# Performance work log

Measured on AMD Instinct MI355X. Metric: run time of the kernel, lower is better.

The kernel has to match this reference:

```python
import math
import jax, jax.numpy as jnp
from jax import lax

D_MODEL = 1024
BATCH = 4
SEQ = 4096
DEPTH = 2

CHUNK = 64
EPS = 1e-6
D_MIX = D_MODEL
CONV_K = 4

SSD_HEADS = 8
SSD_HEAD_DIM = 64
SSD_DIM = SSD_HEADS * SSD_HEAD_DIM
SSD_GROUPS = 2
SSD_STATE = 128
SSD_CONV_DIM = SSD_DIM + 2 * SSD_GROUPS * SSD_STATE

ATT_HEADS = 4
ATT_KV_HEADS = 2
ATT_HEAD_DIM = 64
ATT_DIM = ATT_HEADS * ATT_HEAD_DIM
ATT_KV_DIM = ATT_KV_HEADS * ATT_HEAD_DIM
WINDOW = 128
WIN_CHUNKS = WINDOW // CHUNK

GDN_HEADS = 4
GDN_HEAD_K = 64
GDN_HEAD_V = 64
GDN_KDIM = GDN_HEADS * GDN_HEAD_K
GDN_DIM = GDN_HEADS * GDN_HEAD_V
GDN_CONV_DIM = 2 * GDN_KDIM + GDN_DIM

FF = ((8 * D_MODEL // 3 + 255) // 256) * 256

IN_SIZES = (ATT_DIM, ATT_KV_DIM, ATT_KV_DIM,
            SSD_DIM, SSD_CONV_DIM, SSD_HEADS,
            GDN_CONV_DIM, GDN_DIM, GDN_HEADS, GDN_HEADS)
IN_COLS = sum(IN_SIZES)


def _offsets(sizes):
    out, acc = [], 0
    for s in sizes[:-1]:
        acc += s
        out.append(acc)
    return out


def rmsnorm(x, w):
    xf = x.astype(jnp.float32)
    y = xf * lax.rsqrt(jnp.mean(xf * xf, axis=-1, keepdims=True) + EPS)
    return (y * w.astype(jnp.float32)).astype(x.dtype)


def l2norm(x):
    return x * lax.rsqrt(jnp.sum(x * x, axis=-1, keepdims=True) + EPS)


def causal_dwconv(x, w, b=None):
    k = w.shape[0]
    t = x.shape[1]
    xp = jnp.pad(x, ((0, 0), (k - 1, 0), (0, 0)))
    y = xp[:, 0:t] * w[0]
    for i in range(1, k):
        y = y + xp[:, i:i + t] * w[i]
    if b is not None:
        y = y + b
    return y


def alibi_slopes(n):
    return 2.0 ** (-8.0 * jnp.arange(1, n + 1, dtype=jnp.float32) / n)


def lower_exp_diff(cs):
    n = cs.shape[-1]
    tril = jnp.tril(jnp.ones((n, n), dtype=bool))
    diff = cs[..., :, None] - cs[..., None, :]
    return jnp.where(tril, jnp.exp(jnp.where(tril, diff, 0.0)), 0.0)


def swa_sink_alibi(q, k, v, sinks):
    bsz, t = q.shape[0], q.shape[1]
    nc = t // CHUNK
    grp = ATT_HEADS // ATT_KV_HEADS
    band = (WIN_CHUNKS + 1) * CHUNK
    qc = q.reshape(bsz, nc, CHUNK, ATT_KV_HEADS, grp, ATT_HEAD_DIM)
    padw = ((0, 0), (WIN_CHUNKS * CHUNK, 0), (0, 0))
    kp = jnp.pad(k, padw).reshape(bsz, nc + WIN_CHUNKS, CHUNK, ATT_KV_HEADS, ATT_HEAD_DIM)
    vp = jnp.pad(v, padw).reshape(bsz, nc + WIN_CHUNKS, CHUNK, ATT_KV_HEADS, ATT_HEAD_DIM)
    kb = jnp.concatenate([kp[:, j:j + nc] for j in range(WIN_CHUNKS + 1)], axis=2)
    vb = jnp.concatenate([vp[:, j:j + nc] for j in range(WIN_CHUNKS + 1)], axis=2)
    s = jnp.einsum('bcikgd,bcjkd->bckgij', qc, kb).astype(jnp.float32) * (ATT_HEAD_DIM ** -0.5)
    qi = jnp.arange(CHUNK)[:, None]
    kj = jnp.arange(band)[None, :]
    dist = jnp.abs(qi + WIN_CHUNKS * CHUNK - kj).astype(jnp.float32)
    slopes = alibi_slopes(ATT_HEADS).reshape(ATT_KV_HEADS, grp)
    s = s - slopes[:, :, None, None] * dist
    key_chunk = jnp.arange(nc)[:, None] - WIN_CHUNKS + (jnp.arange(band) // CHUNK)[None, :]
    valid = key_chunk >= 0
    s = jnp.where(valid[None, :, None, None, None, :], s, -jnp.inf)
    sink = jnp.broadcast_to(sinks.astype(jnp.float32).reshape(1, 1, ATT_KV_HEADS, grp, 1, 1),
                            s.shape[:-1] + (1,))
    p = jax.nn.softmax(jnp.concatenate([s, sink], axis=-1), axis=-1)[..., :band]
    o = jnp.einsum('bckgij,bcjkd->bcikgd', p.astype(v.dtype), vb)
    return o.reshape(bsz, t, ATT_DIM)


def ssd_mixer(z, xbc, dt, conv_w, conv_b, dt_bias, a_log, d_skip, norm_w):
    bsz, t = xbc.shape[0], xbc.shape[1]
    nc = t // CHUNK
    hpg = SSD_HEADS // SSD_GROUPS
    xbc = jax.nn.silu(causal_dwconv(xbc, conv_w, conv_b)).astype(jnp.float32)
    xs, bm, cm = jnp.split(xbc, [SSD_DIM, SSD_DIM + SSD_GROUPS * SSD_STATE], axis=-1)
    xs = xs.reshape(bsz, t, SSD_HEADS, SSD_HEAD_DIM)
    bm = jnp.repeat(bm.reshape(bsz, t, SSD_GROUPS, SSD_STATE), hpg, axis=2)
    cm = jnp.repeat(cm.reshape(bsz, t, SSD_GROUPS, SSD_STATE), hpg, axis=2)
    dt = jax.nn.softplus(dt.astype(jnp.float32) + dt_bias.astype(jnp.float32))
    a = -jnp.exp(a_log.astype(jnp.float32))
    xc = (xs * dt[..., None]).reshape(bsz, nc, CHUNK, SSD_HEADS, SSD_HEAD_DIM)
    bc = bm.reshape(bsz, nc, CHUNK, SSD_HEADS, SSD_STATE)
    cc = cm.reshape(bsz, nc, CHUNK, SSD_HEADS, SSD_STATE)
    da = (dt * a).reshape(bsz, nc, CHUNK, SSD_HEADS).transpose(0, 3, 1, 2)
    a_cs = jnp.cumsum(da, axis=-1)
    lmat = lower_exp_diff(a_cs)
    scores = jnp.einsum('bclhn,bcshn->bhcls', cc, bc) * lmat
    y_diag = jnp.einsum('bhcls,bcshp->bclhp', scores, xc)
    decay_states = jnp.exp(a_cs[..., -1:] - a_cs)
    chunk_states = jnp.einsum('bclhn,bhcl,bclhp->bchpn', bc, decay_states, xc)
    chunk_decay = jnp.exp(a_cs[..., -1])

    def step(state, inp):
        new, dec = inp
        return state * dec[..., None, None] + new, state

    init = jnp.zeros((bsz, SSD_HEADS, SSD_HEAD_DIM, SSD_STATE), jnp.float32)
    _, prev = lax.scan(step, init, (chunk_states.transpose(1, 0, 2, 3, 4),
                                    chunk_decay.transpose(2, 0, 1)))
    prev = prev.transpose(1, 0, 2, 3, 4)
    y_off = jnp.einsum('bclhn,bchpn,bhcl->bclhp', cc, prev, jnp.exp(a_cs))
    y = (y_diag + y_off).reshape(bsz, t, SSD_HEADS, SSD_HEAD_DIM) + xs * d_skip.astype(jnp.float32)[:, None]
    g = y.reshape(bsz, t, SSD_DIM) * jax.nn.silu(z.astype(jnp.float32))
    g = g.reshape(bsz, t, SSD_GROUPS, SSD_DIM // SSD_GROUPS)
    g = g * lax.rsqrt(jnp.mean(g * g, axis=-1, keepdims=True) + EPS)
    return (g.reshape(bsz, t, SSD_DIM) * norm_w.astype(jnp.float32)).astype(z.dtype)


def gdn_mixer(qkv, z, b, a, conv_w, dt_bias, a_log, norm_w):
    bsz, t = qkv.shape[0], qkv.shape[1]
    nc = t // CHUNK
    qkv = jax.nn.silu(causal_dwconv(qkv, conv_w)).astype(jnp.float32)
    q, k, v = jnp.split(qkv, [GDN_KDIM, 2 * GDN_KDIM], axis=-1)
    q = l2norm(q.reshape(bsz, t, GDN_HEADS, GDN_HEAD_K)) * (GDN_HEAD_K ** -0.5)
    k = l2norm(k.reshape(bsz, t, GDN_HEADS, GDN_HEAD_K))
    v = v.reshape(bsz, t, GDN_HEADS, GDN_HEAD_V)
    beta = jax.nn.sigmoid(b.astype(jnp.float32))
    g = -jnp.exp(a_log.astype(jnp.float32)) * jax.nn.softplus(a.astype(jnp.float32) + dt_bias.astype(jnp.float32))

    def chunks(u):
        return u.reshape(bsz, nc, CHUNK, GDN_HEADS, u.shape[-1]).transpose(0, 3, 1, 2, 4)

    qc, kc, vc = chunks(q), chunks(k), chunks(v)
    betac = beta.reshape(bsz, nc, CHUNK, GDN_HEADS).transpose(0, 3, 1, 2)
    gc = jnp.cumsum(g.reshape(bsz, nc, CHUNK, GDN_HEADS).transpose(0, 3, 1, 2), axis=-1)
    decay = lower_exp_diff(gc)
    kbeta = kc * betac[..., None]
    strict = jnp.tril(jnp.einsum('bhcid,bhcjd->bhcij', kbeta, kc) * decay, -1)
    rhs = jnp.concatenate([vc * betac[..., None], kbeta * jnp.exp(gc)[..., None]], axis=-1)
    sol = lax.linalg.triangular_solve(strict, rhs, left_side=True, lower=True, unit_diagonal=True)
    u, w = jnp.split(sol, [GDN_HEAD_V], axis=-1)
    qk = jnp.einsum('bhcid,bhcjd->bhcij', qc, kc) * decay

    def step(state, inp):
        q_i, k_i, u_i, w_i, qk_i, g_i = inp
        v_new = u_i - jnp.einsum('bhld,bhde->bhle', w_i, state)
        o = (jnp.einsum('bhld,bhde->bhle', q_i * jnp.exp(g_i)[..., None], state)
             + jnp.einsum('bhls,bhse->bhle', qk_i, v_new))
        g_last = g_i[..., -1]
        state = (state * jnp.exp(g_last)[..., None, None]
                 + jnp.einsum('bhld,bhle->bhde', k_i * jnp.exp(g_last[..., None] - g_i)[..., None], v_new))
        return state, o

    xs = tuple(jnp.moveaxis(u_, 2, 0) for u_ in (qc, kc, u, w, qk, gc))
    init = jnp.zeros((bsz, GDN_HEADS, GDN_HEAD_K, GDN_HEAD_V), jnp.float32)
    _, o = lax.scan(step, init, xs)
    o = o.transpose(1, 0, 3, 2, 4).reshape(bsz, t, GDN_HEADS, GDN_HEAD_V)
    o = o * lax.rsqrt(jnp.mean(o * o, axis=-1, keepdims=True) + EPS) * norm_w.astype(jnp.float32)
    o = o * jax.nn.silu(z.astype(jnp.float32).reshape(bsz, t, GDN_HEADS, GDN_HEAD_V))
    return o.reshape(bsz, t, GDN_DIM).astype(z.dtype)


def setup_inputs(seed: int = 0) -> dict:
    key = jax.random.key(seed)
    ks = jax.random.split(key, 24)
    L = DEPTH

    def nrm(k, shape, scale):
        return jax.random.normal(k, shape, jnp.float32) * scale

    def gain(k, shape):
        return 1.0 + 0.05 * jax.random.normal(k, shape, jnp.float32)

    def dt_bias_init(k, shape):
        u = jax.random.uniform(k, shape, jnp.float32, math.log(1e-3), math.log(1e-1))
        dtv = jnp.exp(u)
        return dtv + jnp.log(-jnp.expm1(-dtv))

    def a_log_init(k, shape):
        return jnp.log(jax.random.uniform(k, shape, jnp.float32, 1.0, 16.0))

    return {
        "x": nrm(ks[0], (BATCH, SEQ, D_MODEL), 1.0),
        "pre_mix_norm": gain(ks[1], (L, D_MODEL)),
        "post_mix_norm": gain(ks[2], (L, D_MODEL)),
        "pre_ffn_norm": gain(ks[3], (L, D_MODEL)),
        "post_ffn_norm": gain(ks[4], (L, D_MODEL)),
        "w_in": nrm(ks[5], (L, D_MODEL, IN_COLS), D_MODEL ** -0.5),
        "w_out": nrm(ks[6], (L, D_MIX, D_MODEL), D_MIX ** -0.5),
        "attn_sinks": nrm(ks[7], (L, ATT_HEADS), 0.5),
        "ssd_conv_w": nrm(ks[8], (L, CONV_K, SSD_CONV_DIM), CONV_K ** -0.5),
        "ssd_conv_b": nrm(ks[9], (L, SSD_CONV_DIM), 0.01),
        "ssd_dt_bias": dt_bias_init(ks[10], (L, SSD_HEADS)),
        "ssd_A_log": a_log_init(ks[11], (L, SSD_HEADS)),
        "ssd_D": 1.0 + 0.1 * jax.random.normal(ks[12], (L, SSD_HEADS), jnp.float32),
        "ssd_norm_w": gain(ks[13], (L, SSD_DIM)),
        "gdn_conv_w": nrm(ks[14], (L, CONV_K, GDN_CONV_DIM), CONV_K ** -0.5),
        "gdn_dt_bias": dt_bias_init(ks[15], (L, GDN_HEADS)),
        "gdn_A_log": a_log_init(ks[16], (L, GDN_HEADS)),
        "gdn_norm_w": gain(ks[17], (L, GDN_HEAD_V)),
        "ffn_w_gate": nrm(ks[18], (L, D_MODEL, FF), D_MODEL ** -0.5),
        "ffn_w_up": nrm(ks[19], (L, D_MODEL, FF), D_MODEL ** -0.5),
        "ffn_w_down": nrm(ks[20], (L, FF, D_MODEL), FF ** -0.5),
    }


def reference(x, pre_mix_norm, post_mix_norm, pre_ffn_norm, post_ffn_norm, w_in, w_out,
              attn_sinks, ssd_conv_w, ssd_conv_b, ssd_dt_bias, ssd_A_log, ssd_D, ssd_norm_w,
              gdn_conv_w, gdn_dt_bias, gdn_A_log, gdn_norm_w, ffn_w_gate, ffn_w_up, ffn_w_down):
    offs = _offsets(IN_SIZES)
# ... rest of the reference not shown
```

## Files before the change

kernel.hip:

```cpp
#include <hip/hip_runtime.h>
#include <hip/hip_cooperative_groups.h>
#include <cstdio>
#include <cstdint>
namespace cg = cooperative_groups;
namespace pg8 {
#define PG8_LAS __attribute__((address_space(3)))
typedef unsigned short bf16_t;
typedef short bf16x8 __attribute__((ext_vector_type(8)));
typedef float f32x4 __attribute__((ext_vector_type(4)));
typedef unsigned u32x4 __attribute__((ext_vector_type(4)));
constexpr int BM = 256, BK = 64, HALF = 128, HTB = HALF * BK * 2  , STAGE_BYTES = 8 * HTB, NXCD = 8, WGM = 8;

__host__ __device__ __forceinline__ int lds_byte(int r, int c) { const int st = (r >> 4) * 2 + (c >> 5), rr = r & 15, cc = c & 31, ob = rr * 64 + cc * 2; return st * 1024 + (ob ^ (((ob >> 9) & 1) << 5)); }
__host__ __device__ __forceinline__ void stage_rc(int b, int& R, int& C) { const int st = b / 1024, sb = b % 1024, swz = sb ^ (((sb >> 9) & 1) << 5); R = (st >> 1) * 16 + swz / 64; C = (st & 1) * 32 + (swz % 64) / 2; }
__host__ __device__ __forceinline__ int perm32(int rho) { const int n = rho >> 4, i = rho & 15; return 8 * (i >> 2) + 4 * n + (i & 3); }

struct Unit { int pm, pn; };
struct Gemm { const bf16_t* A; const bf16_t* Bt; int M, N, K; };

struct StaticOrder {
    int nM, nN, nwg, G, c;
    __host__ __device__ void init(int M, int N, int G_, int c_) { nM = M / BM; nN = N / BM; nwg = nM * nN; G = G_; c = c_; }
    __host__ __device__ bool next(int i, Unit& u) const {
        const long L = (long)i * G + c; if (L >= nwg) return false;
// ... 412 lines not shown
            sum += __expf(sink - mx);
            const float inv = frcp(sum);
#pragma unroll
            for (int nt = 0; nt < 12; ++nt) Ps[r * 200 + nt * 16 + (lane & 15)] = (bf16)f2bf(s[nt][j] * inv);
        }
    }
    __syncthreads();
#pragma unroll
    for (int nt = 0; nt < 4; ++nt) {
        const f32x4 acc = mma_tile(Vt + nt * 16 * 200, 200, Ps + wave * 16 * 200, 200, 192, lane, (f32x4){0.f, 0.f, 0.f, 0.f});
        const int r = wave * 16 + (lane & 15), g = r >> 6, i = r & 63, d0 = nt * 16 + (lane >> 4) * 4;
        u32x2 o; o.x = pk2(acc[0], acc[1]); o.y = pk2(acc[2], acc[3]);
        *(u32x2*)(MIX + (t0 + i) * DM + (kvh * 2 + g) * 64 + d0) = o;
    }
    __syncthreads();
}

template <int NCOLS> struct RawTile {
    static constexpr int VPR = NCOLS / 8, NV = 67 * VPR, NIT = (NV + 511) / 512;
    u32x4 r[NIT];
    DEV void issue(const bf16* PROJ, size_t t0, int c, int col0, int tid) {
#pragma unroll
        for (int k = 0; k < NIT; ++k) { const int idx = tid + k * 512, row = idx / VPR, v = idx % VPR;
            r[k] = (u32x4){0u, 0u, 0u, 0u};
            if (idx < NV && (c > 0 || row >= 3)) r[k] = *(const u32x4*)(PROJ + (size_t)((long)t0 - 3 + row) * NPROJ + col0 + v * 8); }
    }
    DEV void commit(LAS bf16* Raw, int rawld, int dcol0, int tid) const {
#pragma unroll
        for (int k = 0; k < NIT; ++k) { const int idx = tid + k * 512, row = idx / VPR, v = idx % VPR;
            if (idx < NV) *(LAS u32x4*)(Raw + row * rawld + dcol0 + v * 8) = r[k]; }
    }
};
DEV void ssd_p1_unit(const Params& p, int l, int u, LAS unsigned char* lds, int tid) {
    asm volatile("" : "+v"(tid));
    const int b = u >> 7, c = (u >> 1) & 63, g = u & 1, wave = tid >> 6, lane = tid & 63;
    const bf16* PROJ = (const bf16*)(p.ws + WS_PROJ);
    const float* SMALL = (const float*)(p.ws + WS_SMALL);
    float* ACS = (float*)(p.ws + WS_ACS); float* CDEC = (float*)(p.ws + WS_CDEC);
    bf16* STATES = (bf16*)(p.ws + WS_STATES); bf16* YPART = (bf16*)(p.ws + WS_YPART); bf16* CCONV = (bf16*)(p.ws + WS_CCONV);
    LAS bf16* XsT = (LAS bf16*)lds;
    LAS bf16* Bm = XsT + 4 * 64 * 72;
    LAS bf16* Cm = Bm + 64 * 136;
    LAS bf16* BmT = Cm + 64 * 136;
    LAS bf16* Sc = BmT + 128 * 72;
    LAS bf16* Raw = Sc;
    LAS float* dtS = (LAS float*)(Sc + 4 * 64 * 72);
    LAS float* acsS = dtS + 256;
    LAS float* fS = acsS + 256;
    const size_t t0 = (size_t)b * SEQ + (size_t)c * CH;
    RawTile<256> R1; RawTile<128> R2b, R2c;
    R1.issue(PROJ, t0, c, 1024 + g * 256, tid); R2b.issue(PROJ, t0, c, 1024 + 512 + g * 128, tid); R2c.issue(PROJ, t0, c, 1024 + 768 + g * 128, tid);
    if (tid < 256) {
        const int h = tid >> 6, hh = g * 4 + h;
        const float dt = softplus(SMALL[(t0 + lane) * 16 + hh] + p.sdt_bias[l * 8 + hh]);
        const float a = -expf(p.sA_log[l * 8 + hh]);
        const float acs = wave_incl_scan(dt * a, lane);
        const float alast = rdlane(acs, 63);
        dtS[tid] = dt; acsS[tid] = acs; fS[tid] = dt * expf(alast - acs);
        ACS[(t0 + lane) * 8 + hh] = acs;
        if (lane == 63) CDEC[((size_t)b * NCH + c) * 8 + hh] = expf(acs);
    }
    R1.commit(Raw, 256, 0, tid);
    __syncthreads();
    {
        const int ch = tid & 255, half = tid >> 8, chg = g * 256 + ch, h = ch >> 6, pp = ch & 63;
        const float* cw = p.sconv_w + (size_t)l * 4096 + chg; const float w0 = cw[0], w1 = cw[1024], w2 = cw[2048], w3 = cw[3072], bias = p.sconv_b[l * 1024 + chg];
        const int r0 = half * 32;
        float x0 = bf2f(Raw[(r0 + 0) * 256 + ch]), x1 = bf2f(Raw[(r0 + 1) * 256 + ch]), x2 = bf2f(Raw[(r0 + 2) * 256 + ch]);
        LAS bf16* dst = XsT + h * 64 * 72 + pp * 72 + r0;
        for (int r = 0; r < 32; ++r) { const float x3 = bf2f(Raw[(r0 + r + 3) * 256 + ch]);
            const float y = silu(w0 * x0 + w1 * x1 + w2 * x2 + w3 * x3 + bias);
            dst[r] = (bf16)f2bf(y); x0 = x1; x1 = x2; x2 = x3; }
    }
    __syncthreads();
    R2b.commit(Raw, 256, 0, tid); R2c.commit(Raw, 256, 128, tid);
    __syncthreads();
    {
        const int ch = tid & 255, half = tid >> 8, isC = ch >> 7, n = ch & 127, chg = 512 + isC * 256 + g * 128 + n;
        const float* cw = p.sconv_w + (size_t)l * 4096 + chg; const float w0 = cw[0], w1 = cw[1024], w2 = cw[2048], w3 = cw[3072], bias = p.sconv_b[l * 1024 + chg];
        const int r0 = half * 32;
        float x0 = bf2f(Raw[(r0 + 0) * 256 + ch]), x1 = bf2f(Raw[(r0 + 1) * 256 + ch]), x2 = bf2f(Raw[(r0 + 2) * 256 + ch]);
        for (int r = 0; r < 32; ++r) { const float x3 = bf2f(Raw[(r0 + r + 3) * 256 + ch]);
            const bf16 y = (bf16)f2bf(silu(w0 * x0 + w1 * x1 + w2 * x2 + w3 * x3 + bias));
            if (isC) Cm[(r0 + r) * 136 + n] = y; else { Bm[(r0 + r) * 136 + n] = y; BmT[n * 72 + r0 + r] = y; }
            x0 = x1; x1 = x2; x2 = x3; }
    }
    __syncthreads();
    for (int idx = tid; idx < 1024; idx += 512) { const int r = idx >> 4, v = idx & 15; *(u32x4*)(CCONV + (t0 + r) * 256 + g * 128 + v * 8) = *(const LAS u32x4*)(Cm + r * 136 + v * 8); }
#pragma unroll
    for (int ti = 0; ti < 2; ++ti) {
        const int tt = wave * 2 + ti, mt = tt >> 2, nt = tt & 3;
        f32x4 acc = (f32x4){0.f, 0.f, 0.f, 0.f};
        if (nt <= mt) acc = mma_tile(Bm + nt * 16 * 136, 136, Cm + mt * 16 * 136, 136, 128, lane, acc);
        const int lr = mt * 16 + (lane & 15), s0 = nt * 16 + (lane >> 4) * 4;
#pragma unroll
        for (int h = 0; h < 4; ++h) { const f32x4 as = *(const LAS f32x4*)(acsS + h * 64 + s0), ds = *(const LAS f32x4*)(dtS + h * 64 + s0); const float al = acsS[h * 64 + lr];
            float v[4];
#pragma unroll
            for (int j = 0; j < 4; ++j) v[j] = (s0 + j <= lr) ? acc[j] * __expf(al - as[j]) * ds[j] : 0.f;
            u32x2 o; o.x = pk2(v[0], v[1]); o.y = pk2(v[2], v[3]);
            *(LAS u32x2*)(Sc + h * 64 * 72 + lr * 72 + s0) = o; }
    }
    __syncthreads();
    {
        const int h = wave >> 1, hh = g * 4 + h; const float Dh = p.sD[l * 8 + hh];
#pragma unroll 2
        for (int ti = 0; ti < 8; ++ti) { const int tt = (wave & 1) * 8 + ti, mt = tt >> 2, nt = tt & 3;
            const f32x4 acc = mma_tile(XsT + h * 64 * 72 + nt * 16 * 72, 72, Sc + h * 64 * 72 + mt * 16 * 72, 72, 64, lane, (f32x4){0.f, 0.f, 0.f, 0.f});
            const int lr = mt * 16 + (lane & 15), p0 = nt * 16 + (lane >> 4) * 4;
            const LAS bf16* xp = XsT + h * 64 * 72 + p0 * 72 + lr;
            u32x2 o; o.x = pk2(acc[0] + Dh * bf2f(xp[0]), acc[1] + Dh * bf2f(xp[72])); o.y = pk2(acc[2] + Dh * bf2f(xp[144]), acc[3] + Dh * bf2f(xp[216]));
            *(u32x2*)(YPART + (t0 + lr) * 512 + hh * 64 + p0) = o; }
#pragma unroll
        for (int pi = 0; pi < 2; ++pi) { const int pt = (wave & 1) * 2 + pi;
            bf16x8 xf[2];
#pragma unroll
            for (int k = 0; k < 2; ++k) { const int l0 = k * 32 + (lane >> 4) * 8;
                const u32x4 xw = *(const LAS u32x4*)(XsT + h * 64 * 72 + (pt * 16 + (lane & 15)) * 72 + l0);
                const f32x4 f0 = *(const LAS f32x4*)(fS + h * 64 + l0), f1 = *(const LAS f32x4*)(fS + h * 64 + l0 + 4);
                u32x4 o; o.x = pk2(bflo(xw.x) * f0.x, bfhi(xw.x) * f0.y); o.y = pk2(bflo(xw.y) * f0.z, bfhi(xw.y) * f0.w);
                o.z = pk2(bflo(xw.z) * f1.x, bfhi(xw.z) * f1.y); o.w = pk2(bflo(xw.w) * f1.z, bfhi(xw.w) * f1.w);
                xf[k] = __builtin_bit_cast(bf16x8, o); }
            for (int nt = 0; nt < 8; ++nt) {
                f32x4 acc = (f32x4){0.f, 0.f, 0.f, 0.f};
#pragma unroll
                for (int k = 0; k < 2; ++k) { const bf16x8 bfr = *(const LAS bf16x8*)(BmT + (nt * 16 + (lane & 15)) * 72 + k * 32 + (lane >> 4) * 8);
                    acc = __builtin_amdgcn_mfma_f32_16x16x32_bf16(bfr, xf[k], acc, 0, 0, 0); }
                u32x2 o; o.x = pk2(acc[0], acc[1]); o.y = pk2(acc[2], acc[3]);
                *(u32x2*)(STATES + ((((size_t)b * NCH + c) * 8 + hh) * 64 + pt * 16 + (lane & 15)) * 128 + nt * 16 + (lane >> 4) * 4) = o; } }
    }
    __syncthreads();
}
DEV void ssd_scan_all(const Params& p, int bx, LAS unsigned char* lds, int tid) {
    asm volatile("" : "+v"(tid));
    bf16* STATES = (bf16*)(p.ws + WS_STATES); const float* CDEC = (const float*)(p.ws + WS_CDEC);
    LAS float* decS = (LAS float*)lds;
    const int idx = bx * 512 + tid, b = idx >> 15, rem = idx & 32767, hh = rem >> 12, pn2 = rem & 4095;
    if (tid < 64) decS[tid] = CDEC[((size_t)b * NCH + tid) * 8 + hh];
    unsigned* base = (unsigned*)(STATES + ((size_t)b * NCH * 8 + hh) * 8192) + pn2;
    unsigned nw[NCH];
#pragma unroll
    for (int c = 0; c < NCH; ++c) nw[c] = base[(size_t)c * 8 * 4096];
    __syncthreads();
    float s0 = 0.f, s1 = 0.f;
#pragma unroll
    for (int c = 0; c < NCH; ++c) { const float d = decS[c];
        base[(size_t)c * 8 * 4096] = pk2(s0, s1);
        s0 = s0 * d + bflo(nw[c]); s1 = s1 * d + bfhi(nw[c]); }
    __syncthreads();
}
DEV void ssd_p3_unit(const Params& p, int l, int u, LAS unsigned char* lds, int tid) {
    asm volatile("" : "+v"(tid));
    const int b = u >> 7, c = (u >> 1) & 63, g = u & 1, wave = tid >> 6, lane = tid & 63;
    const bf16* PROJ = (const bf16*)(p.ws + WS_PROJ); const float* ACS = (const float*)(p.ws + WS_ACS);
    const bf16* STATES = (const bf16*)(p.ws + WS_STATES); const bf16* YPART = (const bf16*)(p.ws + WS_YPART); const bf16* CCONV = (const bf16*)(p.ws + WS_CCONV);
    bf16* MIX = (bf16*)(p.ws + WS_MIX);
    LAS bf16* Cm = (LAS bf16*)lds;
    LAS bf16* Prev = Cm + 64 * 136;
    LAS float* Gb = (LAS float*)Prev;
    LAS float* acsS = (LAS float*)(Prev + 4 * 64 * 136);
    const size_t t0 = (size_t)b * SEQ + (size_t)c * CH;
    const int h = wave >> 1, hh = g * 4 + h;
    u32x4 rc[2], rp[8]; u32x2 ry[8], rz[8]; float racs = 0.f;
#pragma unroll
    for (int k = 0; k < 2; ++k) { const int idx = tid + k * 512, r = idx >> 4, v = idx & 15; rc[k] = *(const u32x4*)(CCONV + (t0 + r) * 256 + g * 128 + v * 8); }
#pragma unroll
    for (int k = 0; k < 8; ++k) { const int idx = tid + k * 512, hq = idx >> 10, r = (idx >> 4) & 63, v = idx & 15;
        rp[k] = *(const u32x4*)(STATES + ((((size_t)b * NCH + c) * 8 + g * 4 + hq) * 64 + r) * 128 + v * 8); }
    if (tid < 256) racs = ACS[(t0 + (tid & 63)) * 8 + g * 4 + (tid >> 6)];
#pragma unroll
    for (int ti = 0; ti < 8; ++ti) { const int tt = (wave & 1) * 8 + ti, mt = tt >> 2, nt = tt & 3, lr = mt * 16 + (lane & 15), p0 = nt * 16 + (lane >> 4) * 4;
        ry[ti] = *(const u32x2*)(YPART + (t0 + lr) * 512 + hh * 64 + p0); rz[ti] = *(const u32x2*)(PROJ + (t0 + lr) * NPROJ + 512 + hh * 64 + p0); }
#pragma unroll
    for (int k = 0; k < 2; ++k) { const int idx = tid + k * 512, r = idx >> 4, v = idx & 15; *(LAS u32x4*)(Cm + r * 136 + v * 8) = rc[k]; }
#pragma unroll
    for (int k = 0; k < 8; ++k) { const int idx = tid + k * 512, hq = idx >> 10, r = (idx >> 4) & 63, v = idx & 15; *(LAS u32x4*)(Prev + hq * 64 * 136 + r * 136 + v * 8) = rp[k]; }
    if (tid < 256) acsS[tid] = racs;
    __syncthreads();
    f32x4 acc[8];
    for (int rq_ = 0; rq_ < RP3_MMA; ++rq_) {
#pragma unroll
    for (int ti = 0; ti < 8; ++ti) { const int tt = (wave & 1) * 8 + ti, mt = tt >> 2, nt = tt & 3;
        acc[ti] = mma_tile(Prev + h * 64 * 136 + nt * 16 * 136, 136, Cm + mt * 16 * 136, 136, 128, lane, (f32x4){0.f, 0.f, 0.f, 0.f}); }
    asm volatile("" ::: "memory"); }
    __syncthreads();
#pragma unroll
    for (int ti = 0; ti < 8; ++ti) { const int tt = (wave & 1) * 8 + ti, mt = tt >> 2, nt = tt & 3, lr = mt * 16 + (lane & 15), p0 = nt * 16 + (lane >> 4) * 4;
        const float ea = __expf(acsS[h * 64 + lr]);
        f32x4 gv;
        gv.x = (bflo(ry[ti].x) + ea * acc[ti][0]) * silu(bflo(rz[ti].x)); gv.y = (bfhi(ry[ti].x) + ea * acc[ti][1]) * silu(bfhi(rz[ti].x));
        gv.z = (bflo(ry[ti].y) + ea * acc[ti][2]) * silu(bflo(rz[ti].y)); gv.w = (bfhi(ry[ti].y) + ea * acc[ti][3]) * silu(bfhi(rz[ti].y));
        *(LAS f32x4*)(Gb + lr * 260 + h * 64 + p0) = gv; }
    __syncthreads();
    {
        const int lr = tid >> 3, part = tid & 7;
        const f32x4* nwp = (const f32x4*)(p.snorm_w + (size_t)l * 512 + g * 256 + part * 32);
        f32x4 nw[8], v[8]; float ss = 0.f;
#pragma unroll
        for (int k = 0; k < 8; ++k) nw[k] = nwp[k];
#pragma unroll
        for (int k = 0; k < 8; ++k) { v[k] = *(const LAS f32x4*)(Gb + lr * 260 + part * 32 + k * 4); ss += (v[k].x * v[k].x + v[k].y * v[k].y) + (v[k].z * v[k].z + v[k].w * v[k].w); }
        ss = red8_sum(ss);
        const float rstd = rsqrtf(ss * (1.0f / 256.0f) + EPS);
        bf16* dst = MIX + (t0 + lr) * DM + 256 + g * 256 + part * 32;
#pragma unroll
        for (int k = 0; k < 4; ++k) { const f32x4 a = v[2 * k] * rstd * nw[2 * k], bq = v[2 * k + 1] * rstd * nw[2 * k + 1];
            u32x4 o; o.x = pk2(a.x, a.y); o.y = pk2(a.z, a.w); o.z = pk2(bq.x, bq.y); o.w = pk2(bq.z, bq.w);
            *(u32x4*)(dst + 8 * k) = o; }
    }
    __syncthreads();
}

struct GdnPF { u32x4 rr[4]; float sb, sa; };
DEV void gdn_pre_issue(const Params& p, int u, int tid, GdnPF& pf) {
    const int b = u >> 8, c = (u >> 2) & 63, hg = u & 3, lane = tid & 63;
    const bf16* PROJ = (const bf16*)(p.ws + WS_PROJ); const float* SMALL = (const float*)(p.ws + WS_SMALL);
    const size_t t0 = (size_t)b * SEQ + (size_t)c * CH;
#pragma unroll
    for (int k = 0; k < 4; ++k) { const int idx = tid + k * 512, row = idx / 24, rem = idx % 24, seg = rem >> 3, v = rem & 7;
        pf.rr[k] = (u32x4){0u, 0u, 0u, 0u};
        if (idx < 67 * 24 && (c > 0 || row >= 3)) pf.rr[k] = *(const u32x4*)(PROJ + (size_t)((long)t0 - 3 + row) * NPROJ + 2048 + seg * 256 + hg * 64 + v * 8); }
    pf.sb = 0.f; pf.sa = 0.f;
    if ((tid >> 6) == 0) { pf.sb = SMALL[(t0 + lane) * 16 + 8 + hg]; pf.sa = SMALL[(t0 + lane) * 16 + 12 + hg]; }
}
DEV void gdn_pre_unit(const Params& p, int l, int u, int unext, LAS unsigned char* lds, int tid, GdnPF& pf) {
    asm volatile("" : "+v"(tid));
    const int b = u >> 8, c = (u >> 2) & 63, hg = u & 3, wave = tid >> 6, lane = tid & 63;
    const int ub = (b * 4 + hg) * 64 + c;
    const bf16* PROJ = (const bf16*)(p.ws + WS_PROJ); const float* SMALL = (const float*)(p.ws + WS_SMALL);
    bf16* GU = (bf16*)(p.ws + WS_GU) + (size_t)ub * 4096; bf16* GW = (bf16*)(p.ws + WS_GW) + (size_t)ub * 4096; bf16* GQE = (bf16*)(p.ws + WS_GQE) + (size_t)ub * 4096;
    bf16* GQK = (bf16*)(p.ws + WS_GQK) + (size_t)ub * 4096; bf16* GKDT = (bf16*)(p.ws + WS_GKDT) + (size_t)ub * 4096; float* EGL = (float*)(p.ws + WS_EGL);
    LAS bf16* Raw = (LAS bf16*)lds;
    LAS float* Xn = (LAS float*)lds;
    LAS float* Qs = (LAS float*)(lds + 25728);
    LAS float* Ks = Qs + 64 * 65;
    LAS float* Vs = Ks + 64 * 65;
    LAS float* Am = Vs + 64 * 65;
    LAS float* betaS = Am + 64 * 64;
    LAS float* gcS = betaS + 64;
    LAS float* scwS = gcS + 64;
    LAS float* egS = scwS + 64;
    LAS float* kdS = egS + 64;
    LAS float* R = kdS + 64;
    LAS float* At = R + 64 * 128;
    LAS float* Dv = At + 64 * 64;
    const size_t t0 = (size_t)b * SEQ + (size_t)c * CH;
    if (wave == 0) {
        const float beta = frcp(1.0f + expf(-pf.sb));
        const float gg = -expf(p.gA_log[l * 4 + hg]) * softplus(pf.sa + p.gdt_bias[l * 4 + hg]);
        const float gc = wave_incl_scan(gg, lane);
        const float glast = rdlane(gc, 63), eg = expf(gc);
        betaS[lane] = beta; gcS[lane] = gc; scwS[lane] = beta * eg; egS[lane] = eg; kdS[lane] = expf(glast - gc);
        if (lane == 63) EGL[ub] = eg;
    }
#pragma unroll
    for (int k = 0; k < 4; ++k) { const int idx = tid + k * 512, row = idx / 24, rem = idx % 24;
        if (idx < 67 * 24) *(LAS u32x4*)(Raw + row * 192 + rem * 8) = pf.rr[k]; }
    __syncthreads();
    for (int rq_ = 0; rq_ < RG_CONV; ++rq_)
#pragma unroll
    for (int seg = 0; seg < 3; ++seg) {
        const float* cw = p.gconv_w + (size_t)l * 3072 + seg * 256 + hg * 64 + lane; const float w0 = cw[0], w1 = cw[768], w2 = cw[1536], w3 = cw[2304];
        LAS float* dst = seg == 0 ? Qs : (seg == 1 ? Ks : Vs);
        const int r0 = wave * 8;
        float x0 = bf2f(Raw[(r0 + 0) * 192 + seg * 64 + lane]), x1 = bf2f(Raw[(r0 + 1) * 192 + seg * 64 + lane]), x2 = bf2f(Raw[(r0 + 2) * 192 + seg * 64 + lane]);
#pragma unroll
        for (int r = 0; r < 8; ++r) { const float x3 = bf2f(Raw[(r0 + r + 3) * 192 + seg * 64 + lane]);
            float y = silu(w0 * x0 + w1 * x1 + w2 * x2 + w3 * x3);
            if (seg < 2) { const float ss = wave_sum(y * y); y *= rsqrtf(ss + EPS); if (seg == 0) y *= 0.125f; }
            dst[(r0 + r) * 65 + lane] = y; x0 = x1; x1 = x2; x2 = x3; }
    }
    __syncthreads();
    for (int rq_ = 0; rq_ < RG_KK; ++rq_)
    {
        for (int t = wave; t < 20; t += 8) {
            const bool isqk = t >= 10; const int idx = isqk ? t - 10 : t;
            const int mt = idx >= 6 ? 3 : (idx >= 3 ? 2 : (idx >= 1 ? 1 : 0)), nt = idx - mt * (mt + 1) / 2;
            const LAS float* ap = (isqk ? Qs : Ks) + (mt * 16 + (lane & 15)) * 65 + (lane >> 4);
            const LAS float* bp = Ks + (nt * 16 + (lane & 15)) * 65 + (lane >> 4);
            f32x4 acc = (f32x4){0.f, 0.f, 0.f, 0.f};
#pragma unroll
            for (int ks = 0; ks < 16; ++ks) acc = __builtin_amdgcn_mfma_f32_16x16x4f32(ap[ks * 4], bp[ks * 4], acc, 0, 0, 0);
            const int j = nt * 16 + (lane & 15), i0 = mt * 16 + (lane >> 4) * 4; const float gj = gcS[j];
            float v[4];
#pragma unroll
            for (int jj = 0; jj < 4; ++jj) { const int i = i0 + jj; const float dec = (j <= i) ? __expf(gcS[i] - gj) : 0.f;
                v[jj] = isqk ? acc[jj] * dec : ((j < i) ? betaS[i] * acc[jj] * dec : 0.f); }
            if (!isqk) {
#pragma unroll
                for (int jj = 0; jj < 4; ++jj) Am[(i0 + jj) * 64 + j] = v[jj];
                *(LAS f32x4*)(At + j * 64 + i0) = (f32x4){v[0], v[1], v[2], v[3]};
            } else {
#pragma unroll
                for (int jj = 0; jj < 4; ++jj) GQK[(i0 + jj) * 64 + j] = (bf16)f2bf(v[jj]);
            }
        }
        { const int e0 = tid * 8, i = e0 >> 6, j = e0 & 63; if ((j >> 4) > (i >> 4)) *(u32x4*)(GQK + e0) = (u32x4){0u, 0u, 0u, 0u}; }
    }
    __syncthreads();
    if (unext >= 0) gdn_pre_issue(p, unext, tid, pf);
    for (int rq_ = 0; rq_ < RG_SOLVE; ++rq_) {
    if (wave == 7) {
        const int bb = lane >> 4, cc = lane & 15;
        float x[16];
#pragma unroll
        for (int i = 0; i < 16; ++i) {
            float acc = (i == cc) ? 1.f : 0.f;
#pragma unroll
            for (int q4 = 0; q4 < 4; ++q4) if (q4 * 4 < i) { const f32x4 a = *(const LAS f32x4*)(Am + (bb * 16 + i) * 64 + bb * 16 + q4 * 4);
                if (q4 * 4 + 0 < i) acc -= a.x * x[q4 * 4 + 0];
                if (q4 * 4 + 1 < i) acc -= a.y * x[q4 * 4 + 1];
                if (q4 * 4 + 2 < i) acc -= a.z * x[q4 * 4 + 2];
                if (q4 * 4 + 3 < i) acc -= a.w * x[q4 * 4 + 3]; }
            x[i] = acc;
            Dv[bb * 256 + i * 16 + cc] = acc;
        }
    } else {
#pragma unroll 4
        for (int e = tid; e < 8192; e += 448) { const int i = e >> 7, col = e & 127;
            R[e] = (col < 64) ? Vs[i * 65 + col] * betaS[i] : Ks[i * 65 + col - 64] * scwS[i]; }
#pragma unroll 4
        for (int e = tid; e < 4096; e += 448) { const int r = e >> 6, d = e & 63;
            if (rq_ == 0) GQE[e] = (bf16)f2bf(Qs[r * 65 + d] * egS[r]);
            GKDT[e] = (bf16)f2bf(Ks[d * 65 + r] * kdS[d]); }
    }
    __syncthreads();
    {
        const int col = tid & 127, q = tid >> 7;
        bf16* dstg = (col >= 64 ? GW : GU) + (col & 63);
#pragma unroll 1
        for (int rb = 0; rb < 4; ++rb) {
            if (rb > 0) {
                LAS float* rp = R + (16 * rb + 4 * q) * 128 + col;
                float r0 = rp[0], r1 = rp[128], r2 = rp[256], r3 = rp[384];
                const LAS float* xp = Xn + col; const LAS float* ap = At + 16 * rb + 4 * q;
#pragma unroll 8
                for (int j = 0; j < 16 * rb; ++j) { const float xj = xp[j * 128]; const f32x4 a = *(const LAS f32x4*)(ap + j * 64);
                    r0 -= a.x * xj; r1 -= a.y * xj; r2 -= a.z * xj; r3 -= a.w * xj; }
                rp[0] = r0; rp[128] = r1; rp[256] = r2; rp[384] = r3;
                __syncthreads();
            }
            float rv[16];
#pragma unroll
            for (int jj = 0; jj < 16; ++jj) rv[jj] = R[(16 * rb + jj) * 128 + col];
#pragma unroll
            for (int k = 0; k < 4; ++k) { const int ii = 4 * q + k; const LAS f32x4* dp = (const LAS f32x4*)(Dv + rb * 256 + ii * 16);
                const f32x4 d0 = dp[0], d1 = dp[1], d2 = dp[2], d3 = dp[3];
                const float acc = ((d0.x * rv[0] + d0.y * rv[1]) + (d0.z * rv[2] + d0.w * rv[3])) + ((d1.x * rv[4] + d1.y * rv[5]) + (d1.z * rv[6] + d1.w * rv[7]))
                                + ((d2.x * rv[8] + d2.y * rv[9]) + (d2.z * rv[10] + d2.w * rv[11])) + ((d3.x * rv[12] + d3.y * rv[13]) + (d3.z * rv[14] + d3.w * rv[15]));
                Xn[(16 * rb + ii) * 128 + col] = acc; dstg[(16 * rb + ii) * 64] = (bf16)f2bf(acc); }
            __syncthreads();
        }
    }
    }
}
DEV void gdn_scan_block(const Params& p, int bh2, LAS unsigned char* lds, int tid) {
    asm volatile("" : "+v"(tid));
    const int bh = bh2 >> 1, half = bh2 & 1;
    const int b = bh >> 2, hg = bh & 3, wave = tid >> 6, lane = tid & 63;
    const size_t ub0 = (size_t)bh * 64;
    const bf16* GM0 = (const bf16*)(p.ws + WS_GW) + ub0 * 4096; const bf16* GM1 = (const bf16*)(p.ws + WS_GQE) + ub0 * 4096;
    const bf16* GM2 = (const bf16*)(p.ws + WS_GQK) + ub0 * 4096; const bf16* GM3 = (const bf16*)(p.ws + WS_GKDT) + ub0 * 4096;
    const bf16* GM4 = (const bf16*)(p.ws + WS_GU) + ub0 * 4096;
    const float* EGL = (const float*)(p.ws + WS_EGL) + ub0;
    bf16* MIX = (bf16*)(p.ws + WS_MIX);
    LAS bf16* OPS = (LAS bf16*)lds;
    LAS bf16* PRV = OPS + 2 * 5 * 4608;
    LAS float* egS = (LAS float*)(PRV + 4 * 2 * 1152);
    if (tid < 64) egS[tid] = EGL[tid];
    if (wave >= 2 && wave < 4) {
        __syncthreads();
        for (int c = 0; c < NCH; ++c) __syncthreads();
    } else if (wave < 2) {
        const int es = half * 2 + wave, fr = lane & 15, fq = lane >> 4;
        LAS bf16* Stp = PRV + wave * 2304; LAS bf16* Vtp = Stp + 1152;
        for (int i = lane; i < 1152; i += 64) Stp[i] = 0;
        f32x4 Sacc[4];
#pragma unroll
        for (int mt = 0; mt < 4; ++mt) Sacc[mt] = (f32x4){0.f, 0.f, 0.f, 0.f};
        bf16* obase = MIX + ((size_t)b * SEQ + fr) * DM + 768 + hg * 64 + es * 16 + fq * 4;
        __syncthreads();
#pragma unroll 2
        for (int c = 0; c < NCH; ++c) {
            const LAS bf16* Wb = OPS + (c & 1) * 5 * 4608;
            const int fo = fr * 72 + fq * 8;
            const bf16x8 fS0 = *(const LAS bf16x8*)(Stp + fo), fS1 = *(const LAS bf16x8*)(Stp + fo + 32);
            bf16x8 fW[4][2], fQE[4][2], fQK[4][2], fKD[4][2]; u32x2 uw[4];
#pragma unroll
            for (int mt = 0; mt < 4; ++mt)
#pragma unroll
                for (int ks = 0; ks < 2; ++ks) fW[mt][ks] = *(const LAS bf16x8*)(Wb + mt * 16 * 72 + fo + ks * 32);
#pragma unroll
            for (int mt = 0; mt < 4; ++mt) uw[mt] = *(const LAS u32x2*)(Wb + 4 * 4608 + (mt * 16 + fr) * 72 + es * 16 + fq * 4);
#pragma unroll
            for (int mt = 0; mt < 4; ++mt)
#pragma unroll
                for (int ks = 0; ks < 2; ++ks) fQE[mt][ks] = *(const LAS bf16x8*)(Wb + 4608 + mt * 16 * 72 + fo + ks * 32);
#pragma unroll
            for (int mt = 0; mt < 4; ++mt)
#pragma unroll
                for (int ks = 0; ks < 2; ++ks) fKD[mt][ks] = *(const LAS bf16x8*)(Wb + 3 * 4608 + mt * 16 * 72 + fo + ks * 32);
#pragma unroll
            for (int mt = 0; mt < 4; ++mt)
#pragma unroll
                for (int ks = 0; ks < 2; ++ks) fQK[mt][ks] = *(const LAS bf16x8*)(Wb + 2 * 4608 + mt * 16 * 72 + fo + ks * 32);
            const float egl = egS[c];
            f32x4 av[4], ov[4];
#pragma unroll
            for (int mt = 0; mt < 4; ++mt) {
                av[mt] = __builtin_amdgcn_mfma_f32_16x16x32_bf16(fS0, fW[mt][0], (f32x4){0.f, 0.f, 0.f, 0.f}, 0, 0, 0);
                av[mt] = __builtin_amdgcn_mfma_f32_16x16x32_bf16(fS1, fW[mt][1], av[mt], 0, 0, 0); }
#pragma unroll
            for (int mt = 0; mt < 4; ++mt) {
                ov[mt] = __builtin_amdgcn_mfma_f32_16x16x32_bf16(fS0, fQE[mt][0], (f32x4){0.f, 0.f, 0.f, 0.f}, 0, 0, 0);
                ov[mt] = __builtin_amdgcn_mfma_f32_16x16x32_bf16(fS1, fQE[mt][1], ov[mt], 0, 0, 0); }
#pragma unroll
            for (int mt = 0; mt < 4; ++mt) {
                LAS bf16* vp = Vtp + (fq * 4) * 72 + mt * 16 + fr;
                vp[0] = (bf16)f2bf(bflo(uw[mt].x) - av[mt][0]); vp[72] = (bf16)f2bf(bfhi(uw[mt].x) - av[mt][1]);
                vp[144] = (bf16)f2bf(bflo(uw[mt].y) - av[mt][2]); vp[216] = (bf16)f2bf(bfhi(uw[mt].y) - av[mt][3]); }
            const bf16x8 fV0 = *(const LAS bf16x8*)(Vtp + fo), fV1 = *(const LAS bf16x8*)(Vtp + fo + 32);
#pragma unroll
            for (int mt = 0; mt < 4; ++mt) {
                f32x4 sa = Sacc[mt] * egl;
                sa = __builtin_amdgcn_mfma_f32_16x16x32_bf16(fKD[mt][0], fV0, sa, 0, 0, 0);
                sa = __builtin_amdgcn_mfma_f32_16x16x32_bf16(fKD[mt][1], fV1, sa, 0, 0, 0);
                Sacc[mt] = sa;
                u32x2 sw; sw.x = pk2(sa[0], sa[1]); sw.y = pk2(sa[2], sa[3]);
                *(LAS u32x2*)(Stp + fr * 72 + mt * 16 + fq * 4) = sw; }
#pragma unroll
            for (int mt = 0; mt < 4; ++mt) {
                f32x4 o = __builtin_amdgcn_mfma_f32_16x16x32_bf16(fV0, fQK[mt][0], ov[mt], 0, 0, 0);
                o = __builtin_amdgcn_mfma_f32_16x16x32_bf16(fV1, fQK[mt][1], o, 0, 0, 0);
                u32x2 ow; ow.x = pk2(o[0], o[1]); ow.y = pk2(o[2], o[3]);
                *(u32x2*)(obase + ((size_t)c * CH + mt * 16) * DM) = ow; }
            __syncthreads();
        }
    } else {
        const int lt = tid - 256;
        u32x4 rg[4][10];
#define GDN_ISSUE(k, ch) { const size_t co = (size_t)((ch) < NCH ? (ch) : NCH - 1) * 4096; \
            _Pragma("unroll") for (int h2 = 0; h2 < 2; ++h2) { const int idx = lt + h2 * 256, row = idx >> 3, v = idx & 7; \
                rg[k][0 + h2] = *(const u32x4*)(GM0 + co + row * 64 + v * 8); rg[k][2 + h2] = *(const u32x4*)(GM1 + co + row * 64 + v * 8); \
                rg[k][4 + h2] = *(const u32x4*)(GM2 + co + row * 64 + v * 8); rg[k][6 + h2] = *(const u32x4*)(GM3 + co + row * 64 + v * 8); \
                rg[k][8 + h2] = *(const u32x4*)(GM4 + co + row * 64 + v * 8); } }
#define GDN_COMMIT(k, set) { LAS bf16* sb = OPS + (set) * 5 * 4608; \
            _Pragma("unroll") for (int m = 0; m < 5; ++m) _Pragma("unroll") for (int h2 = 0; h2 < 2; ++h2) { const int idx = lt + h2 * 256, row = idx >> 3, v = idx & 7; \
                *(LAS u32x4*)(sb + m * 4608 + row * 72 + v * 8) = rg[k][m * 2 + h2]; } }
        GDN_ISSUE(0, 0) GDN_ISSUE(1, 1) GDN_ISSUE(2, 2) GDN_ISSUE(3, 3)
        GDN_COMMIT(0, 0)
        __syncthreads();
        for (int c = 0; c < NCH; c += 4) {
            GDN_COMMIT(1, 1) GDN_ISSUE(0, c + 4) __syncthreads();
            GDN_COMMIT(2, 0) GDN_ISSUE(1, c + 5) __syncthreads();
            GDN_COMMIT(3, 1) GDN_ISSUE(2, c + 6) __syncthreads();
            GDN_COMMIT(0, 0) GDN_ISSUE(3, c + 7) __syncthreads();
        }
#undef GDN_ISSUE
#undef GDN_COMMIT
    }
}
DEV void gdn_post(const Params& p, int l, int gw, int NGW, int lane) {
    bf16* MIX = (bf16*)(p.ws + WS_MIX); const bf16* PROJ = (const bf16*)(p.ws + WS_PROJ);
    const f32x4 nw = *((const f32x4*)(p.gnorm_w + (size_t)l * 64) + (lane & 15));
    for (int m = gw; m < MTOK; m += NGW) {
        bf16* op = MIX + (size_t)m * DM + 768 + lane * 4;
        const u32x2 ow = *(const u32x2*)op; const u32x2 zw = *(const u32x2*)(PROJ + (size_t)m * NPROJ + 2816 + lane * 4);
        const float o0 = bflo(ow.x), o1 = bfhi(ow.x), o2 = bflo(ow.y), o3 = bfhi(ow.y);
        float ss = (o0 * o0 + o1 * o1) + (o2 * o2 + o3 * o3);
        ss = red16_sum(ss);
        const float rstd = rsqrtf(ss * (1.0f / 64.0f) + EPS);
        u32x2 r; r.x = pk2(o0 * rstd * nw.x * silu(bflo(zw.x)), o1 * rstd * nw.y * silu(bfhi(zw.x))); r.y = pk2(o2 * rstd * nw.z * silu(bflo(zw.y)), o3 * rstd * nw.w * silu(bfhi(zw.y)));
        *(u32x2*)op = r;
    }
}

#define XB_TMO      128
#define XB_XCNT(j)  (256  + 64 * (j))
#define XB_XSUB(j)  (1280 + 64 * (j))
#define XB_XGEN(j)  (2304 + 64 * (j))
#define XB_TOP      3328
#define XB_TOPGEN   3392
#define XCD_BAR_WORDS 3456
#define XB_SPIN_CAP (1u << 18)

__device__ __forceinline__ unsigned xb_ld(unsigned* p)              { return __hip_atomic_load(p, __ATOMIC_RELAXED, __HIP_MEMORY_SCOPE_AGENT); }
__device__ __forceinline__ unsigned xb_add(unsigned* p, unsigned v) { return __hip_atomic_fetch_add(p, v, __ATOMIC_RELAXED, __HIP_MEMORY_SCOPE_AGENT); }
__device__ __forceinline__ unsigned xb_xcc_id() { return (unsigned)__builtin_amdgcn_s_getreg((3 << 11) | 20) & 0xFu; }
#define XB_SPIN(cond, bar) do { unsigned _sp = 0; while (cond) { __builtin_amdgcn_s_sleep(1); \
    if ((++_sp & 255u) == 0u) { if (xb_ld(&(bar)[XB_TMO])) break; if (_sp > XB_SPIN_CAP) { atomicAdd(&(bar)[XB_TMO], 1u); break; } } } } while (0)

struct XcdBarrier {
    unsigned* bar; unsigned x;
    volatile LAS unsigned* st;
};

__device__ __forceinline__ XcdBarrier xcd_barrier_post(unsigned* bar, volatile LAS unsigned* st) {
    XcdBarrier b; b.bar = bar; b.x = xb_xcc_id(); b.st = st;
    if (threadIdx.x == 0) (void)xb_add(&bar[XB_XCNT(b.x)], 1u);
    return b;
}
__device__ __forceinline__ void xcd_barrier_complete(unsigned* bar, unsigned x, unsigned& nloc, unsigned& nx) {
    const unsigned G = gridDim.x * gridDim.y * gridDim.z;
    unsigned sum, cnt, mine, sp = 0u;
    for (;;) {
        sum = 0u; cnt = 0u; mine = 0u;
#pragma unroll
        for (unsigned j = 0; j < 16; ++j) { const unsigned c = xb_ld(&bar[XB_XCNT(j)]); sum += c; cnt += (c > 0u) ? 1u : 0u; mine = (j == x) ? c : mine; }
        if (sum == G) break;
        __builtin_amdgcn_s_sleep(1);
        if ((++sp & 255u) == 0u) { if (xb_ld(&bar[XB_TMO])) break; if (sp > XB_SPIN_CAP) { atomicAdd(&bar[XB_TMO], 1u); break; } }
    }
    nloc = mine > 0u ? mine : 1u; nx = cnt > 0u ? cnt : 1u;
}

__device__ __forceinline__ void xcd_barrier(const XcdBarrier& b) {
    asm volatile("s_waitcnt vmcnt(0)" ::: "memory");
    __syncthreads();
    if (threadIdx.x == 0) {
        unsigned* bar = b.bar;
        __builtin_amdgcn_s_waitcnt(0);
        unsigned nloc = b.st[0], nx = b.st[1];
        if (nloc == 0u) { xcd_barrier_complete(bar, b.x, nloc, nx); b.st[0] = nloc; b.st[1] = nx; }
        const unsigned old = xb_add(&bar[XB_XSUB(b.x)], 1u);
        const unsigned gen = old / nloc;
        if (old + 1u == (gen + 1u) * nloc) {
            __builtin_amdgcn_fence(__ATOMIC_RELEASE, "agent");
            asm volatile("s_waitcnt vmcnt(0)" ::: "memory");
            const unsigned og = xb_add(&bar[XB_TOP], 1u);
            const unsigned tg = og / nx;
            if (og + 1u == (tg + 1u) * nx) xb_add(&bar[XB_TOPGEN], 1u);
            else XB_SPIN(xb_ld(&bar[XB_TOPGEN]) == tg, bar);
            __builtin_amdgcn_fence(__ATOMIC_ACQUIRE, "agent");
            xb_add(&bar[XB_XGEN(b.x)], 1u);
            asm volatile("s_waitcnt vmcnt(0)" ::: "memory");
        } else {
            XB_SPIN(xb_ld(&bar[XB_XGEN(b.x)]) == gen, bar);
            __builtin_amdgcn_fence(__ATOMIC_ACQUIRE, "agent");
            asm volatile("s_waitcnt vmcnt(0)" ::: "memory");
        }
    }
    __syncthreads();
}
__global__ void __launch_bounds__(512, 2) fwd_megakernel(Params p) {
    extern __shared__ __attribute__((aligned(16))) unsigned char lds_raw[];
    cg::grid_group grid = cg::this_grid();
    LAS unsigned char* lds = (LAS unsigned char*)lds_raw;
    const int tid = threadIdx.x, lane = tid & 63, wave = __builtin_amdgcn_readfirstlane(tid >> 6);
    const int G = gridDim.x, bx = blockIdx.x, gw = bx * 8 + wave, NGW = G * 8;
    bf16* XN = (bf16*)(p.ws + WS_XN); float* SMALL = (float*)(p.ws + WS_SMALL); bf16* TMP = (bf16*)(p.ws + WS_TMP);
    bf16* PROJ = (bf16*)(p.ws + WS_PROJ); bf16* MIX = (bf16*)(p.ws + WS_MIX); bf16* HB = (bf16*)(p.ws + WS_H);
    LAS float* wsT = (LAS float*)(lds + 69632);
    volatile LAS unsigned* misc = (volatile LAS unsigned*)(lds + 147200);
    if (tid < 4) misc[tid] = 0u;
    __syncthreads();
    XcdBarrier xbar = xcd_barrier_post((unsigned*)p.ws, misc);
#define GSYNC() xcd_barrier(xbar)

#define PHASE_IDS() int tidp = threadIdx.x; int lq = l; asm volatile("" : "+v"(tidp), "+s"(lq)); const int lanep = tidp & 63; const int wavep = __builtin_amdgcn_readfirstlane(tidp >> 6); const int gwp = bx * 8 + wavep; (void)lanep; (void)gwp; (void)lq
#pragma unroll 1
    for (int l = 0; l < DEPTH; ++l) {
        {
            PHASE_IDS();
            convert_weights(p, lq, lds, gwp, NGW, wavep, lanep);
            if (lq == 0) {
                stage_small(p, 0, wsT, tidp);
                __syncthreads();
                rowpass<0>(p.x, nullptr, nullptr, p.pre_mix, nullptr, XN, SMALL, wsT, gwp, NGW, lanep);
            }
        }
        if (l == 0) grid.sync(); else GSYNC();
#ifdef REP_SYNC
        for (int rep = 0; rep < REP_SYNC; ++rep) GSYNC();
#endif
        {
            pg8::Gemm g{XN, (const bf16*)(p.ws + WS_WIN), MTOK, NPROJ, DM}; pg8::StaticOrder S; S.init(MTOK, NPROJ, G, bx);
            pg8::EpiStoreBf16 E{PROJ, NPROJ};
            for (int rg_ = 0; rg_ < REP_GEMM; ++rg_) { if (rg_) GSYNC(); pg8::gemm_phase<pg8::EpiStoreBf16, pg8::StaticOrder, true, true>(lds, g, S, E); }
        }
        GSYNC();
        {
            PHASE_IDS();
            for (int rep = 0; rep < REP_C; ++rep) { if (rep) GSYNC();
            GdnPF pf; if (bx < 1024) gdn_pre_issue(p, bx, tidp, pf);
            for (int u = bx; u < 1024; u += G) gdn_pre_unit(p, lq, u, (u + G < 1024) ? u + G : -1, lds, tidp, pf); }
        }
        GSYNC();
        {
            PHASE_IDS();
            for (int rep = 0; rep < REP_D; ++rep) { if (rep) GSYNC();
            if (bx < 32) { for (int r2 = 0; r2 < REP_DS; ++r2) gdn_scan_block(p, bx, lds, tidp); }
            else { for (int u = bx - 32; u < 1024; u += G - 32) { if (u < 512) { for (int r2 = 0; r2 < REP_P1; ++r2) ssd_p1_unit(p, lq, u, lds, tidp); } else { for (int r2 = 0; r2 < REP_ATT; ++r2) attn_unit(p, lq, u - 512, lds, tidp); } } } }
        }
        GSYNC();
        {
            PHASE_IDS();
            for (int vb = bx; vb < 256; vb += G) ssd_scan_all(p, vb, lds, tidp);
            gdn_post(p, lq, gwp, NGW, lanep);
        }
        GSYNC();
        {
            PHASE_IDS();
            for (int rep = 0; rep < REP_E; ++rep) {
                if (rep) GSYNC();
                for (int u = bx; u < 512; u += G) ssd_p3_unit(p, lq, u, lds, tidp);
            }
        }
        GSYNC();
        {
            pg8::Gemm g{MIX, (const bf16*)(p.ws + WS_WOUT), MTOK, DM, DM}; pg8::StaticOrder S; S.init(MTOK, DM, G, bx);
            pg8::EpiStoreBf16 E{TMP, DM};
            for (int rg_ = 0; rg_ < REP_GEMM; ++rg_) { if (rg_) GSYNC(); pg8::gemm_phase<pg8::EpiStoreBf16, pg8::StaticOrder, true, true>(lds, g, S, E); }
        }
        GSYNC();
        {
            PHASE_IDS();
            rowpass<1, false, true>(lq == 0 ? p.x : p.out, TMP, p.post_mix + (size_t)lq * DM, p.pre_ffn + (size_t)lq * DM, p.ws + WS_X1, XN, nullptr, wsT, gwp, NGW, lanep);
        }
        GSYNC();
        {
            pg8::Gemm g{XN, (const bf16*)(p.ws + WS_WGU), MTOK, 2 * FF, DM}; pg8::StaticOrder S; S.init(MTOK, 2 * FF, G, bx);
            pg8::EpiSwiGLU E{HB, FF};
            for (int rg_ = 0; rg_ < REP_GEMM; ++rg_) { if (rg_) GSYNC(); pg8::gemm_phase<pg8::EpiSwiGLU, pg8::StaticOrder, true, true>(lds, g, S, E); }
        }
        GSYNC();
        {
            pg8::Gemm g{HB, (const bf16*)(p.ws + WS_WDN), MTOK, DM, FF}; pg8::StaticOrder S; S.init(MTOK, DM, G, bx);
            pg8::EpiStoreBf16 E{TMP, DM};
            for (int rg_ = 0; rg_ < REP_GEMM; ++rg_) { if (rg_) GSYNC(); pg8::gemm_phase<pg8::EpiStoreBf16, pg8::StaticOrder, true, true>(lds, g, S, E); }
        }
        GSYNC();
        {
            PHASE_IDS();
            if (lq + 1 < DEPTH) {
                stage_small(p, lq + 1, wsT, tidp);
                __syncthreads();
                rowpass<2, true, false>(p.ws + WS_X1, TMP, p.post_ffn + (size_t)lq * DM, p.pre_mix + (size_t)(lq + 1) * DM, p.out, XN, SMALL, wsT, gwp, NGW, lanep);
                __syncthreads();
            } else {
                rowpass<3, true, false>(p.ws + WS_X1, TMP, p.post_ffn + (size_t)lq * DM, nullptr, p.out, nullptr, nullptr, wsT, gwp, NGW, lanep);
            }
        }
    }
}

extern "C" void kernel_launch(void* const* d_in, const int* in_sizes, int n_in, void* d_out, int out_size, void* d_ws, size_t ws_size, hipStream_t stream) {
    static int grid = 0;
    if (grid == 0) {
        if (n_in != 21 || out_size != MTOK * DM || ws_size < WS_END) { fprintf(stderr, "kernel_launch: unexpected shapes (n_in %d out %d ws %zu)\n", n_in, out_size, ws_size); grid = -1; return; }
        int dev = 0, cus = 0, per_cu = 0;
        hipGetDevice(&dev); hipDeviceGetAttribute(&cus, hipDeviceAttributeMultiprocessorCount, dev);
        if (hipFuncSetAttribute((const void*)fwd_megakernel, hipFuncAttributeMaxDynamicSharedMemorySize, LDS_BYTES) != hipSuccess) { fprintf(stderr, "kernel_launch: hipFuncSetAttribute failed\n"); grid = -1; return; }
        hipOccupancyMaxActiveBlocksPerMultiprocessor(&per_cu, (const void*)fwd_megakernel, 512, LDS_BYTES);
        if (per_cu < 1) { fprintf(stderr, "kernel_launch: occupancy query says %d blocks per CU\n", per_cu); per_cu = 1; }
        (void)hipGetLastError();
        grid = cus;
// ... 12 lines not shown
```

Before: 1.371 ms.

## Use fp32 MFMA for blocked triangular solve in GDN WY preparation

Rewrites the blocked forward substitution that builds the GDN U/W matrices. Each wave now owns 16 columns and computes its trailing updates and diagonal-block inverse products with 16x16x4 fp32 MFMA instructions instead of scalar FMA loops. The R matrix is no longer precomputed in a separate pass; rows are formed on the fly. Because every wave only touches its own columns, the per-block __syncthreads are replaced with lgkmcnt waits. The diagonal-inverse wave also preloads its Am rows into registers, which raises register pressure and relies on the column partition being exactly wave-private.

```diff
diff --git a/kernel.hip b/kernel.hip
--- a/kernel.hip
+++ b/kernel.hip
@@ -738,12 +738,17 @@
     for (int rq_ = 0; rq_ < RG_SOLVE; ++rq_) {
     if (wave == 7) {
         const int bb = lane >> 4, cc = lane & 15;
+        f32x4 ar[16][4];
+#pragma unroll
+        for (int i = 1; i < 16; ++i)
+#pragma unroll
+            for (int q4 = 0; q4 < 4; ++q4) if (q4 * 4 < i) ar[i][q4] = *(const LAS f32x4*)(Am + (bb * 16 + i) * 64 + bb * 16 + q4 * 4);
         float x[16];
 #pragma unroll
         for (int i = 0; i < 16; ++i) {
             float acc = (i == cc) ? 1.f : 0.f;
 #pragma unroll
-            for (int q4 = 0; q4 < 4; ++q4) if (q4 * 4 < i) { const f32x4 a = *(const LAS f32x4*)(Am + (bb * 16 + i) * 64 + bb * 16 + q4 * 4);
+            for (int q4 = 0; q4 < 4; ++q4) if (q4 * 4 < i) { const f32x4 a = ar[i][q4];
                 if (q4 * 4 + 0 < i) acc -= a.x * x[q4 * 4 + 0];
                 if (q4 * 4 + 1 < i) acc -= a.y * x[q4 * 4 + 1];
                 if (q4 * 4 + 2 < i) acc -= a.z * x[q4 * 4 + 2];
@@ -753,41 +758,44 @@
         }
     } else {
 #pragma unroll 4
-        for (int e = tid; e < 8192; e += 448) { const int i = e >> 7, col = e & 127;
-            R[e] = (col < 64) ? Vs[i * 65 + col] * betaS[i] : Ks[i * 65 + col - 64] * scwS[i]; }
-#pragma unroll 4
         for (int e = tid; e < 4096; e += 448) { const int r = e >> 6, d = e & 63;
             if (rq_ == 0) GQE[e] = (bf16)f2bf(Qs[r * 65 + d] * egS[r]);
             GKDT[e] = (bf16)f2bf(Ks[d * 65 + r] * kdS[d]); }
     }
     __syncthreads();
     {
-        const int col = tid & 127, q = tid >> 7;
+        const int col = wave * 16 + (lane & 15), q = lane >> 4;
         bf16* dstg = (col >= 64 ? GW : GU) + (col & 63);
-#pragma unroll 1
+        const int fr = lane & 15;
+#pragma unroll
         for (int rb = 0; rb < 4; ++rb) {
+            LAS float* rp = R + (16 * rb + 4 * q) * 128 + col;
+            float rh[4];
+#pragma unroll
+            for (int k = 0; k < 4; ++k) { const int i = 16 * rb + 4 * q + k; rh[k] = (col < 64) ? Vs[i * 65 + col] * betaS[i] : Ks[i * 65 + col - 64] * scwS[i]; }
             if (rb > 0) {
-                LAS float* rp = R + (16 * rb + 4 * q) * 128 + col;
-                float r0 = rp[0], r1 = rp[128], r2 = rp[256], r3 = rp[384];
-                const LAS float* xp = Xn + col; const LAS float* ap = At + 16 * rb + 4 * q;
-#pragma unroll 8
-                for (int j = 0; j < 16 * rb; ++j) { const float xj = xp[j * 128]; const f32x4 a = *(const LAS f32x4*)(ap + j * 64);
-                    r0 -= a.x * xj; r1 -= a.y * xj; r2 -= a.z * xj; r3 -= a.w * xj; }
-                rp[0] = r0; rp[128] = r1; rp[256] = r2; rp[384] = r3;
-                __syncthreads();
+                float af[12], xf[12];
+#pragma unroll
+                for (int ks = 0; ks < 4 * rb; ++ks) { af[ks] = Am[(16 * rb + fr) * 64 + 4 * ks + q]; xf[ks] = Xn[(4 * ks + q) * 128 + col]; }
+                f32x4 pacc = (f32x4){0.f, 0.f, 0.f, 0.f};
+#pragma unroll
+                for (int ks = 0; ks < 4 * rb; ++ks) pacc = __builtin_amdgcn_mfma_f32_16x16x4f32(af[ks], xf[ks], pacc, 0, 0, 0);
+                rh[0] -= pacc[0]; rh[1] -= pacc[1]; rh[2] -= pacc[2]; rh[3] -= pacc[3];
             }
-            float rv[16];
-#pragma unroll
-            for (int jj = 0; jj < 16; ++jj) rv[jj] = R[(16 * rb + jj) * 128 + col];
-#pragma unroll
-            for (int k = 0; k < 4; ++k) { const int ii = 4 * q + k; const LAS f32x4* dp = (const LAS f32x4*)(Dv + rb * 256 + ii * 16);
-                const f32x4 d0 = dp[0], d1 = dp[1], d2 = dp[2], d3 = dp[3];
-                const float acc = ((d0.x * rv[0] + d0.y * rv[1]) + (d0.z * rv[2] + d0.w * rv[3])) + ((d1.x * rv[4] + d1.y * rv[5]) + (d1.z * rv[6] + d1.w * rv[7]))
-                                + ((d2.x * rv[8] + d2.y * rv[9]) + (d2.z * rv[10] + d2.w * rv[11])) + ((d3.x * rv[12] + d3.y * rv[13]) + (d3.z * rv[14] + d3.w * rv[15]));
-                Xn[(16 * rb + ii) * 128 + col] = acc; dstg[(16 * rb + ii) * 64] = (bf16)f2bf(acc); }
-            __syncthreads();
-        }
-    }
+            rp[0] = rh[0]; rp[128] = rh[1]; rp[256] = rh[2]; rp[384] = rh[3];
+            asm volatile("s_waitcnt lgkmcnt(0)" ::: "memory");
+            float df[4], rf[4];
+#pragma unroll
+            for (int ks = 0; ks < 4; ++ks) { df[ks] = Dv[rb * 256 + fr * 16 + 4 * ks + q]; rf[ks] = R[(16 * rb + 4 * ks + q) * 128 + col]; }
+            f32x4 xacc = (f32x4){0.f, 0.f, 0.f, 0.f};
+#pragma unroll
+            for (int ks = 0; ks < 4; ++ks) xacc = __builtin_amdgcn_mfma_f32_16x16x4f32(df[ks], rf[ks], xacc, 0, 0, 0);
+#pragma unroll
+            for (int k = 0; k < 4; ++k) { const int ii = 4 * q + k; Xn[(16 * rb + ii) * 128 + col] = xacc[k]; dstg[(16 * rb + ii) * 64] = (bf16)f2bf(xacc[k]); }
+            asm volatile("s_waitcnt lgkmcnt(0)" ::: "memory");
+        }
+    }
+    __syncthreads();
     }
 }
 DEV void gdn_scan_block(const Params& p, int bh2, LAS unsigned char* lds, int tid) {
```

New measurement: 1.352 ms. About the same (-1.4%).
